# Kernel tuning notes

Measured on AMD Instinct MI355X. Metric: run time of the kernel, lower is better.

## Reference

```python
"""Hybrid decoder trunk: 4 pre-RMSNorm residual layers (YOCO-style dual path).

Layers 0..N_A-1 : chunked causal gMLP spatial-gating token mixer + causal ConvFFN.
After layer N_A-1: one shared K/V/forget-gate side computed from the residual stream.
Layers N_A..DEPTH-1 : forgetting attention (FoX) reading the shared K/V/forget-gate
                     cumulative sums, own query/output-gate projections, + ConvFFN.
Final RMSNorm.

Input  x: (BATCH, SEQ, D_MODEL) float32
Output  : (BATCH, SEQ, D_MODEL)
"""
import jax, jax.numpy as jnp
from jax import lax

D_MODEL = 2048
BATCH = 4
SEQ = 4096
DEPTH = 4

N_A = DEPTH // 2
N_B = DEPTH - N_A

CHUNK = 128
A_WIDTH = D_MODEL
A_GROUPS = 16
A_GROUP_DIM = A_WIDTH // A_GROUPS

N_HEADS = 16
HEAD_DIM = 128
ATT_WIDTH = N_HEADS * HEAD_DIM
Q_BLOCK = 128

FFN_DIM = 5632
CONV_W = 3

EPS = 1e-6


def rmsnorm(x, g):
    xf = x.astype(jnp.float32)
    r = lax.rsqrt(jnp.mean(xf * xf, axis=-1, keepdims=True) + EPS)
    return (xf * r).astype(x.dtype) * g


def chunked_gmlp(xn, w_in, v_norm, w_s, b_s, w_out):
    """u * (W_s v + b) with W_s a per-group causal (lower-triangular) CHUNK x CHUNK matrix."""
    B, S, _ = xn.shape
    z = jax.nn.gelu(xn @ w_in, approximate=False)
    u, v = jnp.split(z, 2, axis=-1)
    v = rmsnorm(v, v_norm)
    v = v.reshape(B, S // CHUNK, CHUNK, A_GROUPS, A_GROUP_DIM)
    causal = jnp.tril(jnp.ones((CHUNK, CHUNK), dtype=bool))
    w = jnp.where(causal[None], w_s, jnp.zeros_like(w_s))
    mixed = jnp.einsum('gts,bnsgc->bntgc', w, v) + b_s.T[:, :, None]
    gated = u * mixed.reshape(B, S, A_WIDTH)
    return gated @ w_out


def conv_ffn(xn, w_up, conv_w, conv_b, w_down):
    """up-projection -> causal depthwise conv (width 3) -> SiLU gate * value -> down."""
    S = xn.shape[1]
    h = xn @ w_up
    hp = jnp.pad(h, ((0, 0), (CONV_W - 1, 0), (0, 0)))
    h = sum(hp[:, k:k + S] * conv_w[k] for k in range(CONV_W)) + conv_b
    gate, val = jnp.split(h, 2, axis=-1)
    return (jax.nn.silu(gate) * val) @ w_down


def fox_shared_kv(h, kv_norm, w_kvf, b_f, k_norm):
    """Shared key side: keys (QK-normed), values, cumulative log forget gates."""
    B, S, _ = h.shape
    xn = rmsnorm(h, kv_norm)
    kvf = xn @ w_kvf
    k = kvf[..., :ATT_WIDTH].reshape(B, S, N_HEADS, HEAD_DIM)
    v = kvf[..., ATT_WIDTH:2 * ATT_WIDTH].reshape(B, S, N_HEADS, HEAD_DIM)
    f = kvf[..., 2 * ATT_WIDTH:] + b_f
    k = rmsnorm(k, k_norm).transpose(0, 2, 1, 3)
    v = v.transpose(0, 2, 1, 3)
    log_f = jax.nn.log_sigmoid(f.astype(jnp.float32))
    c = jnp.cumsum(log_f, axis=1).transpose(0, 2, 1)
    return k, v, c


def forgetting_attention(xn, w_qg, q_norm, w_out, k, v, c):
    """softmax(q.k/sqrt(d) + c[t] - c[s]) over s <= t, swept in 128-query blocks."""
    B, S, _ = xn.shape
    qg = xn @ w_qg
    q, g = jnp.split(qg, 2, axis=-1)
    q = rmsnorm(q.reshape(B, S, N_HEADS, HEAD_DIM), q_norm).transpose(0, 2, 1, 3)
    scale = HEAD_DIM ** -0.5
    outs = []
    for i in range(S // Q_BLOCK):
        lo, hi = i * Q_BLOCK, (i + 1) * Q_BLOCK
        qb = q[:, :, lo:hi]
        kb = k[:, :, :hi]
        vb = v[:, :, :hi]
        s = (jnp.einsum('bhqd,bhkd->bhqk', qb, kb).astype(jnp.float32) * scale
             + c[:, :, lo:hi, None] - c[:, :, None, :hi])
        mask = (lo + jnp.arange(Q_BLOCK))[:, None] >= jnp.arange(hi)[None, :]
        s = jnp.where(mask, s, -jnp.inf)
        p = jax.nn.softmax(s, axis=-1).astype(vb.dtype)
        outs.append(jnp.einsum('bhqk,bhkd->bhqd', p, vb))
    o = jnp.concatenate(outs, axis=2).transpose(0, 2, 1, 3).reshape(B, S, ATT_WIDTH)
    o = o * jax.nn.sigmoid(g)
    return o @ w_out


def setup_inputs(seed: int = 0) -> dict:
    key = jax.random.key(seed)
    ks = jax.random.split(key, 24)
    f32 = jnp.float32

    def nrm(k, shape, scale):
        return jax.random.normal(k, shape, f32) * scale

    def gain(k, shape):
        return 1.0 + 0.02 * jax.random.normal(k, shape, f32)

    return {
        "x": jax.random.normal(ks[0], (BATCH, SEQ, D_MODEL), f32),
        "a_norm": gain(ks[1], (N_A, D_MODEL)),
        "a_w_in": nrm(ks[2], (N_A, D_MODEL, 2 * A_WIDTH), D_MODEL ** -0.5),
        "a_v_norm": gain(ks[3], (N_A, A_WIDTH)),
        "a_w_s": nrm(ks[4], (N_A, A_GROUPS, CHUNK, CHUNK), 0.5 * CHUNK ** -0.5),
        "a_b_s": 1.0 + 0.1 * jax.random.normal(ks[5], (N_A, A_GROUPS, CHUNK), f32),
        "a_w_out": nrm(ks[6], (N_A, A_WIDTH, D_MODEL), A_WIDTH ** -0.5),
        "kv_norm": gain(ks[7], (D_MODEL,)),
        "w_kvf": nrm(ks[8], (D_MODEL, 2 * ATT_WIDTH + N_HEADS), D_MODEL ** -0.5),
        "b_f": jax.random.uniform(ks[9], (N_HEADS,), f32, 2.0, 5.0),
        "k_norm": gain(ks[10], (HEAD_DIM,)),
        "b_norm": gain(ks[11], (N_B, D_MODEL)),
        "b_w_qg": nrm(ks[12], (N_B, D_MODEL, 2 * ATT_WIDTH), D_MODEL ** -0.5),
        "q_norm": gain(ks[13], (N_B, HEAD_DIM)),
        "b_w_out": nrm(ks[14], (N_B, ATT_WIDTH, D_MODEL), ATT_WIDTH ** -0.5),
        "f_norm": gain(ks[15], (DEPTH, D_MODEL)),
        "f_w_up": nrm(ks[16], (DEPTH, D_MODEL, 2 * FFN_DIM), D_MODEL ** -0.5),
        "f_conv_w": jnp.zeros((DEPTH, CONV_W, 2 * FFN_DIM), f32).at[:, CONV_W - 1].set(1.0)
                    + nrm(ks[17], (DEPTH, CONV_W, 2 * FFN_DIM), 0.3),
        "f_conv_b": nrm(ks[18], (DEPTH, 2 * FFN_DIM), 0.01),
        "f_w_down": nrm(ks[19], (DEPTH, FFN_DIM, D_MODEL), FFN_DIM ** -0.5),
        "final_norm": gain(ks[20], (D_MODEL,)),
    }


def reference(x, a_norm, a_w_in, a_v_norm, a_w_s, a_b_s, a_w_out,
              kv_norm, w_kvf, b_f, k_norm,
              b_norm, b_w_qg, q_norm, b_w_out,
              f_norm, f_w_up, f_conv_w, f_conv_b, f_w_down, final_norm):
    h = x
    k_sh = v_sh = c_sh = None
    for l in range(DEPTH):
        if l < N_A:
            h = h + chunked_gmlp(rmsnorm(h, a_norm[l]), a_w_in[l], a_v_norm[l],
                                 a_w_s[l], a_b_s[l], a_w_out[l])
        else:
            j = l - N_A
            h = h + forgetting_attention(rmsnorm(h, b_norm[j]), b_w_qg[j], q_norm[j],
                                         b_w_out[j], k_sh, v_sh, c_sh)
        h = h + conv_ffn(rmsnorm(h, f_norm[l]), f_w_up[l], f_conv_w[l],
                         f_conv_b[l], f_w_down[l])
        if l == N_A - 1:
            k_sh, v_sh, c_sh = fox_shared_kv(h, kv_norm, w_kvf, b_f, k_norm)
    return rmsnorm(h, final_norm)
```

## Files before the change

kernel.hip:

```cpp
#include <hip/hip_runtime.h>
#include <hip/hip_cooperative_groups.h>
#include <hip/hip_bf16.h>
#include <cstdio>
#include <cstdint>
namespace cg = cooperative_groups;
__device__ __forceinline__ int opaque_tid() { int t = threadIdx.x; asm volatile("" : "+v"(t)); return t; }
namespace pg8 {
#define PG8_LAS __attribute__((address_space(3)))
typedef unsigned short bf16_t;
typedef short bf16x8 __attribute__((ext_vector_type(8)));
typedef float f32x4 __attribute__((ext_vector_type(4)));
typedef unsigned u32x4 __attribute__((ext_vector_type(4)));
constexpr int BM = 256, BK = 64, HALF = 128, HTB = HALF * BK * 2  , STAGE_BYTES = 8 * HTB, NXCD = 8, WGM = 8;

__host__ __device__ __forceinline__ int lds_byte(int r, int c) { const int st = (r >> 4) * 2 + (c >> 5), rr = r & 15, cc = c & 31, ob = rr * 64 + cc * 2; return st * 1024 + (ob ^ (((ob >> 9) & 1) << 5)); }
__host__ __device__ __forceinline__ void stage_rc(int b, int& R, int& C) { const int st = b / 1024, sb = b % 1024, swz = sb ^ (((sb >> 9) & 1) << 5); R = (st >> 1) * 16 + swz / 64; C = (st & 1) * 32 + (swz % 64) / 2; }
__host__ __device__ __forceinline__ int perm32(int rho) { const int n = rho >> 4, i = rho & 15; return 8 * (i >> 2) + 4 * n + (i & 3); }

struct Unit { int pm, pn; };
struct Gemm { const bf16_t* A; const bf16_t* Bt; int M, N, K; };

struct StaticOrder {
    int nM, nN, nwg, G, c;
    __host__ __device__ void init(int M, int N, int G_, int c_) { nM = M / BM; nN = N / BM; nwg = nM * nN; G = G_; c = c_; }
    __host__ __device__ bool next(int i, Unit& u) const {
        const long L = (long)i * G + c; if (L >= nwg) return false;
        int wgid = (int)L; { const int q = nwg / NXCD, r = nwg % NXCD, xcd = wgid % NXCD, off = wgid / NXCD; wgid = (xcd < r ? xcd * (q + 1) : r * (q + 1) + (xcd - r) * q) + off; }
        const int nig = WGM * nN, gid = wgid / nig, fm = gid * WGM, gsz = (nM - fm) < WGM ? (nM - fm) : WGM;
        u.pm = fm + ((wgid % nig) % gsz); u.pn = (wgid % nig) / gsz; return true;
    }
    __device__ __forceinline__ void a_ready(const Unit&) const {}
    __device__ __forceinline__ void done(const Unit&) const {}
};

__device__ __forceinline__ unsigned cvt_pk_bf16(float lo, float hi) { unsigned r; asm volatile("v_cvt_pk_bf16_f32 %0, %1, %2" : "=v"(r) : "v"(lo), "v"(hi)); return r; }
typedef float f32x2 __attribute__((ext_vector_type(2)));
__device__ __forceinline__ f32x2 gelu_pk(f32x2 v) {
    const f32x2 av = __builtin_elementwise_abs(v), d = av * 0.2316418882f + 1.0f;
    f32x2 t; t.x = __builtin_amdgcn_rcpf(d.x); t.y = __builtin_amdgcn_rcpf(d.y);
    f32x2 q = t * 0.5307027145f + (-0.7265760135f); q = q * t + 0.7107068705f; q = q * t + (-0.142248368f); q = q * t + 0.127414796f; q = q * t;
    const f32x2 s = (v * v) * (-0.72134752044f);
    f32x2 e; e.x = __builtin_amdgcn_exp2f(s.x); e.y = __builtin_amdgcn_exp2f(s.y);
    const f32x2 m = v * (q * e), r = v - m;
    f32x2 o; o.x = v.x < 0.f ? m.x : r.x; o.y = v.y < 0.f ? m.y : r.y; return o;
}
constexpr float RS_INV = 1.0f / 2048.0f, RS_EPS = 1e-6f;
template <int MODE, bool RSCALE> struct EpiBf {
    static constexpr bool PERM = true, AFTER_DRAIN = false;
    bf16_t* O; int ldc; int split_pn; float* ss; const float* rs;
    __device__ __forceinline__ void operator()(const f32x4 (&acc)[2][2][4][2], const Unit& u, int wr, int wc, int fr, int fq) const {
        const int row0 = u.pm * BM + wr * 64 + fr, col0 = u.pn * BM + wc * 32 + 8 * fq;
        const bool up = u.pn >= split_pn;
        float rr[2][4];
#pragma unroll
        for (int ai = 0; ai < 2; ++ai)
#pragma unroll
            for (int m = 0; m < 4; ++m) { rr[ai][m] = 1.f;
                if (RSCALE) { const f32x4* p = (const f32x4*)(rs + (size_t)(row0 + ai * HALF + m * 16) * 32 + fq * 8); const f32x4 a = p[0], b = p[1];
                    float t = ((a[0] + a[1]) + (a[2] + a[3])) + ((b[0] + b[1]) + (b[2] + b[3])); t += __shfl_xor(t, 16); t += __shfl_xor(t, 32); rr[ai][m] = 1.0f / sqrtf(t * RS_INV + RS_EPS); } }
#pragma unroll
        for (int ai = 0; ai < 2; ++ai)
#pragma unroll
            for (int m = 0; m < 4; ++m) { const int row = row0 + ai * HALF + m * 16; bf16_t* rowp = O + (size_t)row * ldc + col0; float s = 0.f;
#pragma unroll
                for (int bj = 0; bj < 2; ++bj) { f32x4 v0 = acc[ai][bj][m][0], v1 = acc[ai][bj][m][1];
                    if (RSCALE) { v0 = v0 * rr[ai][m]; v1 = v1 * rr[ai][m]; }
                    if (MODE == 1) { f32x2 a = gelu_pk((f32x2){v0[0], v0[1]}), b = gelu_pk((f32x2){v0[2], v0[3]}), c = gelu_pk((f32x2){v1[0], v1[1]}), d = gelu_pk((f32x2){v1[2], v1[3]});
                        v0 = (f32x4){a.x, a.y, b.x, b.y}; v1 = (f32x4){c.x, c.y, d.x, d.y};
                        s += (v0[0] * v0[0] + v0[1] * v0[1]) + (v0[2] * v0[2] + v0[3] * v0[3]) + (v1[0] * v1[0] + v1[1] * v1[1]) + (v1[2] * v1[2] + v1[3] * v1[3]); }
                    if (MODE == 2) { if (up) {
#pragma unroll
                        for (int e = 0; e < 4; ++e) { v0[e] = __builtin_amdgcn_rcpf(1.0f + __builtin_amdgcn_exp2f(-1.4426950408889634f * v0[e])); v1[e] = __builtin_amdgcn_rcpf(1.0f + __builtin_amdgcn_exp2f(-1.4426950408889634f * v1[e])); } } }
                    u32x4 w; w.x = cvt_pk_bf16(v0[0], v0[1]); w.y = cvt_pk_bf16(v0[2], v0[3]); w.z = cvt_pk_bf16(v1[0], v1[1]); w.w = cvt_pk_bf16(v1[2], v1[3]);
                    *(u32x4*)(rowp + bj * HALF) = w; }
                if (MODE == 1) { if (up) { s += __shfl_xor(s, 16); s += __shfl_xor(s, 32); if (fq == 0) ss[(size_t)row * 32 + (u.pn - split_pn) * 4 + wc] = s; } } }
    }
};
struct EpiRes {
    static constexpr bool PERM = true, AFTER_DRAIN = false;
    const float* base; float* out; bf16_t* hb; float* rss; int ldc;
    __device__ __forceinline__ void operator()(const f32x4 (&acc)[2][2][4][2], const Unit& u, int wr, int wc, int fr, int fq) const {
        const int row0 = u.pm * BM + wr * 64 + fr, col0 = u.pn * BM + wc * 32 + 8 * fq;
#pragma unroll
        for (int ai = 0; ai < 2; ++ai)
#pragma unroll
            for (int m = 0; m < 4; ++m) { const int row = row0 + ai * HALF + m * 16; const size_t off = (size_t)row * ldc + col0; f32x4 b[2][2]; float s = 0.f;
#pragma unroll
                for (int bj = 0; bj < 2; ++bj)
// ... 340 lines not shown
    if constexpr (F32) {
#pragma unroll
        for (int e = 8; e < 16; ++e) S.tq[e] = *(const f32x4*)QROW(e); SBAR(); }
#undef QROW
    pv_tile<0, SK>(o, vb0, pa0, pa1, pa2, pa3, ACT(even ? NT - 2 : NT - 1));
    if (even) { MASKT(pB0, pB1, NT - 1); partialSM(pB0, pB1, m_reg, mnB, alB); __syncthreads(); RESC(alB);
        finishSM(pB0, pB1, alB, l_reg, pa0, pa1, pa2, pa3); SBAR(); pv_tile<1, SK>(o, vb0, pa0, pa1, pa2, pa3, ACT(NT - 1)); }
    SBAR(); SEAM_K0();
    if (hi == 0) li_l[r32] = l_reg; asm volatile("s_waitcnt lgkmcnt(0)" ::: "memory");
    float rli[16];
#pragma unroll
    for (int r = 0; r < 16; ++r) rli[r] = __builtin_amdgcn_rcpf(li_l[crow(r, hi)]);
    TOut* Ow = cur.O + (size_t)(wid * QBLK) * LDO; const unsigned short* Gw = cur.G + (size_t)(wid * QBLK) * LDG;
#pragma unroll
    for (int r = 0; r < 16; ++r) { const int orow = crow(r, hi);
#pragma unroll
        for (int d0 = 0; d0 < 4; ++d0) { const float v = o[d0][r] * rli[r];
            if constexpr (same_t<TOut, float>::v) { Ow[(size_t)orow * LDO + d0 * 32 + r32] = v; }
            else { const float vn = __shfl_xor(v, 1);
                   if ((r32 & 1) == 0) { const unsigned g2 = *(const unsigned*)(Gw + (size_t)orow * LDG + d0 * 32 + r32);
                       *(unsigned*)(Ow + (size_t)orow * LDO + d0 * 32 + r32) = cvtpk(v * __uint_as_float(g2 << 16), vn * __uint_as_float(g2 & 0xffff0000u)); } } } }
    if constexpr (F32) {
#pragma unroll
        for (int d0 = 0; d0 < 8; ++d0) S.qr[d0] = pack8(S.tq[2 * d0], S.tq[2 * d0 + 1]); }
    __syncthreads();
#undef RESC
#undef KBASE
#undef ACT
#undef MASKT
#undef SEAM_K0
#undef HALF_STEP
}
#undef ROW
#undef VMW
#undef VMWN
#undef SLOAD_H
#undef SWRITE_HK
#undef SWRITE_HV
#undef SWRITE_H
#undef SLOAD_F
#undef SWRITE_KF
#undef SWRITE_VF

__host__ __device__ inline int swa_nx(int nqb, int nramp) { return (nramp + 1) / 2 + (nqb - nramp); }
struct SwaItem { int bh, qb0, qb1; };
__device__ __forceinline__ SwaItem swa_decode(int L, int nqb, int nx) {
    SwaItem it; const int xcd = L & 7, k = L >> 3, gi = k / nx, r = k - gi * nx;
    it.bh = gi * 8 + xcd; const int x = r;
    it.qb0 = x; it.qb1 = nqb - 1 - x;
    return it;
}
struct AttnT { const bf16* Q; const bf16* K; const bf16* V; bf16* O; const unsigned short* G; const unsigned long long* CA; };
__device__ __forceinline__ BlockRef<bf16, bf16> swa_ref(const SwaItem& it, int pass, const AttnT& T, int seq, int nh) {
    const int qb = pass ? it.qb1 : it.qb0, b = it.bh / nh, h = it.bh % nh; const size_t tok0 = (size_t)b * seq;
    BlockRef<bf16, bf16> r;
    r.Q = T.Q + (tok0 + (size_t)qb * QB) * LDQ + h * D; r.O = T.O + (tok0 + (size_t)qb * QB) * LDO + h * D; r.G = T.G + (tok0 + (size_t)qb * QB) * LDG + h * D;
    r.K = T.K + tok0 * LDK + h * D; r.V = T.V + tok0 * LDK + h * D; r.CA = T.CA + (size_t)it.bh * seq; r.P0 = qb * QB;
    return r;
}
__device__ __forceinline__ void attn_phase(char* lds, const AttnT& T, int nb, int nh, int seq) {
    const int W = 1 << 30, nqb = seq / QB, nx = nqb / 2, total = nx * nb * nh, stride = gridDim.x;
    int L = blockIdx.x; if (L >= total) return;
    SwaItem it = swa_decode(L, nqb, nx); int pass = 0;
    BlockRef<bf16, bf16> cur = swa_ref(it, 0, T, seq, nh);
    Seam<bf16> S;
    causal_swa_prime<bf16, bf16>(cur, W, lds, S);
    for (;;) {
        const bool more_pass = pass == 0 && it.qb1 != it.qb0, more_item = L + stride < total, last = !more_pass && !more_item;
        SwaItem itn = it; int passn = pass + 1, Ln = L;
        if (!more_pass) { passn = 0; Ln = more_item ? L + stride : L; itn = swa_decode(Ln, nqb, nx); }
        const BlockRef<bf16, bf16> nxt = last ? cur : swa_ref(itn, passn, T, seq, nh);
        causal_swa_block<bf16, bf16>(cur, nxt, seq, W, lds, S);
        if (last) break;
        cur = nxt; it = itn; pass = passn; L = Ln;
    }
}
#undef KSWZ
#undef SBAR
}
constexpr int DM = 2048, NB = 4, SEQ = 4096, MT = NB * SEQ, FF = 5632, FF2 = 2 * FF, NH = 16, HD = 128, CH = 128, NG = 16;
constexpr float EPS = 1e-6f;
constexpr int NWAVES = 8, NTHREADS = NWAVES * 64;
constexpr size_t MiB = 1u << 20;
constexpr size_t WS_VSS = 0;
constexpr size_t WS_LOGF = 1 * MiB;
constexpr size_t WS_CA = 2 * MiB;
constexpr size_t WS_WSB = 4 * MiB;
constexpr size_t WS_WF = 5 * MiB;
constexpr size_t WS_W_AIN = 6 * MiB;
constexpr size_t WS_W_AOUT = WS_W_AIN + 32 * MiB;
constexpr size_t WS_W_KV = WS_W_AOUT + 16 * MiB;
constexpr size_t WS_W_QG = WS_W_KV + 16 * MiB;
constexpr size_t WS_W_BOUT = WS_W_QG + 32 * MiB;
constexpr size_t WS_W_UP = WS_W_BOUT + 16 * MiB;
constexpr size_t WS_W_DN = WS_W_UP + 176 * MiB;
constexpr size_t WS_XN = WS_W_DN + 88 * MiB;
constexpr size_t WS_XN2 = WS_XN + 64 * MiB;
constexpr size_t WS_KV = WS_XN2 + 64 * MiB;
constexpr size_t WS_BIG = WS_KV + 128 * MiB;
constexpr size_t WS_ACT = WS_BIG + 352 * MiB;
constexpr size_t WS_SSP = WS_ACT + 176 * MiB;
constexpr size_t WS_END = WS_SSP + 2 * MiB;
constexpr int LDS_BYTES = 147456;

typedef unsigned short bf16_t;
typedef float f32x4 __attribute__((ext_vector_type(4)));
typedef unsigned u32x4 __attribute__((ext_vector_type(4)));
typedef unsigned u32x2 __attribute__((ext_vector_type(2)));
typedef short bf16x8 __attribute__((ext_vector_type(8)));
#define LAS __attribute__((address_space(3)))
__device__ __forceinline__ unsigned pk2(float lo, float hi) { return pg8::cvt_pk_bf16(lo, hi); }
__device__ __forceinline__ float bf_lo(unsigned w) { return __uint_as_float(w << 16); }
__device__ __forceinline__ float bf_hi(unsigned w) { return __uint_as_float(w & 0xffff0000u); }
__device__ __forceinline__ float wave_sum(float v) {
#pragma unroll
    for (int o = 1; o < 64; o <<= 1) v += __shfl_xor(v, o);
    return v;
}
struct Args { const float* in[21]; float* out; unsigned char* ws; };

__device__ __forceinline__ int up_row(int n) { return n < FF ? (n >> 7) * 256 + (n & 127) : ((n - FF) >> 7) * 256 + 128 + ((n - FF) & 127); }
constexpr int TR_LDS_PER_WAVE = 64 * 65 * 4;
__device__ __forceinline__ void transpose_item(const float* W, int K, int ld, int ncols, const float* gk, bf16_t* WT, int mode, LAS float* scr, int item, int lane) {
    const int nblk = ncols / 64, kb = item / nblk, nb = item % nblk, k0 = 64 * kb, n0 = 64 * nb, kr = lane >> 4, n4 = (lane & 15) * 4;
    f32x4 v[16];
#pragma unroll
    for (int i = 0; i < 16; ++i) v[i] = *(const f32x4*)(W + (size_t)(k0 + 4 * i + kr) * ld + n0 + n4);
#pragma unroll
    for (int i = 0; i < 16; ++i) { const int kk = 4 * i + kr; const float g = gk ? gk[k0 + kk] : 1.f; LAS float* d = scr + kk * 65 + n4; d[0] = v[i].x * g; d[1] = v[i].y * g; d[2] = v[i].z * g; d[3] = v[i].w * g; }
    asm volatile("s_waitcnt lgkmcnt(0)" ::: "memory");
    const int c = lane & 7; const int r0 = mode ? up_row(n0) : n0;
#pragma unroll
    for (int j = 0; j < 8; ++j) { const int n = (lane >> 3) + 8 * j; const LAS float* p = scr + (8 * c) * 65 + n;
        u32x4 o; o.x = pk2(p[0 * 65], p[1 * 65]); o.y = pk2(p[2 * 65], p[3 * 65]); o.z = pk2(p[4 * 65], p[5 * 65]); o.w = pk2(p[6 * 65], p[7 * 65]);
        *(u32x4*)(WT + (size_t)(r0 + n) * K + k0 + 8 * c) = o; }
    asm volatile("s_waitcnt lgkmcnt(0)" ::: "memory");
}
template <bool F32OUT>
__device__ __forceinline__ void norm_rows(const float* src, const float* g, void* dst, int gw, int NGW, int lane) {
    for (int m = gw; m < MT; m += NGW) {
        const f32x4* xr = (const f32x4*)(src + (size_t)m * DM) + lane; f32x4 v[8]; float s = 0.f;
#pragma unroll
        for (int j = 0; j < 8; ++j) { v[j] = xr[64 * j]; s += (v[j].x * v[j].x + v[j].y * v[j].y) + (v[j].z * v[j].z + v[j].w * v[j].w); }
        const float r = 1.0f / sqrtf(wave_sum(s) * (1.0f / DM) + EPS);
        const f32x4* gr = (const f32x4*)g + lane;
        if constexpr (F32OUT) { f32x4* o = (f32x4*)((float*)dst + (size_t)m * DM) + lane;
#pragma unroll
            for (int j = 0; j < 8; ++j) o[64 * j] = (v[j] * r) * gr[64 * j]; }
        else { u32x2* o = (u32x2*)((bf16_t*)dst + (size_t)m * DM) + lane;
#pragma unroll
            for (int j = 0; j < 8; ++j) { const f32x4 y = (v[j] * r) * gr[64 * j]; u32x2 w; w.x = pk2(y.x, y.y); w.y = pk2(y.z, y.w); o[64 * j] = w; } }
    }
}
__device__ __forceinline__ void headnorm_rows(bf16_t* buf, int ld, const float* gain, int gw, int NGW, int lane) {
    const f32x4 g0 = *(const f32x4*)(gain + (lane & 15) * 8), g1 = *(const f32x4*)(gain + (lane & 15) * 8 + 4);
    for (int m = gw; m < MT; m += NGW) {
        u32x4* p = (u32x4*)(buf + (size_t)m * ld) + lane; u32x4 w[4];
#pragma unroll
        for (int j = 0; j < 4; ++j) w[j] = p[64 * j];
#pragma unroll
        for (int j = 0; j < 4; ++j) {
            float x[8] = {bf_lo(w[j].x), bf_hi(w[j].x), bf_lo(w[j].y), bf_hi(w[j].y), bf_lo(w[j].z), bf_hi(w[j].z), bf_lo(w[j].w), bf_hi(w[j].w)};
            float s = 0.f;
#pragma unroll
            for (int e = 0; e < 8; ++e) s += x[e] * x[e];
            s += __shfl_xor(s, 1); s += __shfl_xor(s, 2); s += __shfl_xor(s, 4); s += __shfl_xor(s, 8);
            const float r = 1.0f / sqrtf(s * (1.0f / HD) + EPS);
            u32x4 o; o.x = pk2(x[0] * r * g0.x, x[1] * r * g0.y); o.y = pk2(x[2] * r * g0.z, x[3] * r * g0.w); o.z = pk2(x[4] * r * g1.x, x[5] * r * g1.y); o.w = pk2(x[6] * r * g1.z, x[7] * r * g1.w);
            p[64 * j] = o; }
    }
}
__device__ __forceinline__ void fgate_rows(const float* h, const bf16_t* wfh, const bf16_t* wfl, const float* bf, float* logf, int gw, int NGW, int lane) {
    const int fr = lane & 15, fq = lane >> 4;
    for (int rg = gw; rg < MT / 16; rg += NGW) {
        const float* hrow = h + (size_t)(rg * 16 + fr) * DM + 8 * fq; const bf16_t* wh = wfh + fr * DM + 8 * fq; const bf16_t* wl = wfl + fr * DM + 8 * fq;
        f32x4 acc = {0.f, 0.f, 0.f, 0.f}; float ssq = 0.f;
#pragma unroll 4
        for (int ks = 0; ks < DM / 32; ++ks) {
            const f32x4 a0 = *(const f32x4*)(hrow + 32 * ks), a1 = *(const f32x4*)(hrow + 32 * ks + 4);
            ssq += (a0.x * a0.x + a0.y * a0.y) + (a0.z * a0.z + a0.w * a0.w) + (a1.x * a1.x + a1.y * a1.y) + (a1.z * a1.z + a1.w * a1.w);
            u32x4 hi; hi.x = pk2(a0.x, a0.y); hi.y = pk2(a0.z, a0.w); hi.z = pk2(a1.x, a1.y); hi.w = pk2(a1.z, a1.w);
            u32x4 lo; lo.x = pk2(a0.x - bf_lo(hi.x), a0.y - bf_hi(hi.x)); lo.y = pk2(a0.z - bf_lo(hi.y), a0.w - bf_hi(hi.y)); lo.z = pk2(a1.x - bf_lo(hi.z), a1.y - bf_hi(hi.z)); lo.w = pk2(a1.z - bf_lo(hi.w), a1.w - bf_hi(hi.w));
            const bf16x8 whv = *(const bf16x8*)(wh + 32 * ks), wlv = *(const bf16x8*)(wl + 32 * ks);
            const bf16x8 hv = __builtin_bit_cast(bf16x8, hi), lv = __builtin_bit_cast(bf16x8, lo);
            acc = __builtin_amdgcn_mfma_f32_16x16x32_bf16(whv, hv, acc, 0, 0, 0);
            acc = __builtin_amdgcn_mfma_f32_16x16x32_bf16(wlv, hv, acc, 0, 0, 0);
            acc = __builtin_amdgcn_mfma_f32_16x16x32_bf16(whv, lv, acc, 0, 0, 0);
        }
        ssq += __shfl_xor(ssq, 16); ssq += __shfl_xor(ssq, 32);
        const float r = 1.0f / sqrtf(ssq * (1.0f / DM) + EPS);
        const f32x4 b = *(const f32x4*)(bf + 4 * fq); f32x4 o;
#pragma unroll
        for (int e = 0; e < 4; ++e) { const float f = acc[e] * r + b[e]; o[e] = fminf(f, 0.f) - log1pf(expf(-fabsf(f))); }
        *(f32x4*)(logf + (size_t)(rg * 16 + fr) * 16 + 4 * fq) = o;
    }
}
__device__ __forceinline__ void scan_seq(const float* logf, unsigned long long* CA, int seq, int lane) {
    const int b = seq >> 4, hh = seq & 15;
    const float* lf = logf + ((size_t)b * SEQ + (size_t)lane * 64) * 16 + hh;
    float v[64];
#pragma unroll
    for (int i = 0; i < 64; ++i) v[i] = lf[i * 16];
// ... 22 lines not shown
            for (int q = 0; q < 8; ++q) { const f32x4 v = p[q]; sq += (v.x + v.y) + (v.z + v.w); }
            rvs[t_] = 1.0f / sqrtf(sq * (1.0f / DM) + EPS); } }
        __syncthreads();
        bf16x8 vf[4];
#pragma unroll
        for (int ks = 0; ks < 4; ++ks) {
            const bf16_t* vp = Z + (size_t)(row0 + 32 * ks + 8 * fq) * 4096 + 2048 + cw + fr; float x[8];
#pragma unroll
            for (int i = 0; i < 8; ++i) x[i] = __uint_as_float((unsigned)vp[(size_t)i * 4096] << 16) * rvs[32 * ks + 8 * fq + i];
            u32x4 w; w.x = pk2(x[0], x[1]); w.y = pk2(x[2], x[3]); w.z = pk2(x[4], x[5]); w.w = pk2(x[6], x[7]); vf[ks] = __builtin_bit_cast(bf16x8, w);
        }
        f32x4 acc[8];
#pragma unroll
        for (int m = 0; m < 8; ++m) { acc[m] = (f32x4){0.f, 0.f, 0.f, 0.f};
#pragma unroll
            for (int ks = 0; ks < 4; ++ks) if (32 * ks <= 16 * m + 15) {
                const bf16x8 wf = *(const bf16x8*)(wsb + ((size_t)(g * 128 + 16 * m + fr) * 128 + 32 * ks + 8 * fq));
                acc[m] = __builtin_amdgcn_mfma_f32_16x16x32_bf16(vf[ks], wf, acc[m], 0, 0, 0); } }
        const f32x4 vn = *(const f32x4*)(vnorm + cw + 4 * fq);
#pragma unroll
        for (int m = 0; m < 8; ++m) { const int t = 16 * m + fr; const size_t row = (size_t)(row0 + t); const float bias = bs[g * 128 + t];
            const u32x2 uu = *(const u32x2*)(Z + row * 4096 + cw + 4 * fq);
            const float o0 = bf_lo(uu.x) * (acc[m][0] * vn[0] + bias), o1 = bf_hi(uu.x) * (acc[m][1] * vn[1] + bias), o2 = bf_lo(uu.y) * (acc[m][2] * vn[2] + bias), o3 = bf_hi(uu.y) * (acc[m][3] * vn[3] + bias);
            u32x2 w; w.x = pk2(o0, o1); w.y = pk2(o2, o3); *(u32x2*)(GATED + row * DM + cw + 4 * fq) = w; }
    }
}
__device__ __forceinline__ void conv_phase(const bf16_t* BIG, const float* cw, const float* cb, bf16_t* ACT) {
    constexpr int NQ = FF / 8, RS = 32, NTASK = NQ * (MT / RS);
    const int tid_ = opaque_tid();
    for (int T = blockIdx.x * NTHREADS + tid_; T < NTASK; T += gridDim.x * NTHREADS) {
        const int q = T % NQ, strip = T / NQ, j0 = 8 * q, pg = (q >> 4) * 256 + (q & 15) * 8, row0 = strip * RS;
        float wg[3][8], wv[3][8], bg[8], bv[8];
#pragma unroll
        for (int k = 0; k < 3; ++k)
#pragma unroll
            for (int e = 0; e < 8; ++e) { wg[k][e] = cw[(size_t)k * FF2 + j0 + e]; wv[k][e] = cw[(size_t)k * FF2 + FF + j0 + e]; }
#pragma unroll
        for (int e = 0; e < 8; ++e) { bg[e] = cb[j0 + e]; bv[e] = cb[FF + j0 + e]; }
        const bf16_t* src = BIG + (size_t)row0 * FF2 + pg; bf16_t* dst = ACT + (size_t)row0 * FF + j0;
        u32x4 g2 = {0u, 0u, 0u, 0u}, g1 = g2, v2 = g2, v1 = g2;
        if ((row0 & (SEQ - 1)) != 0) { g2 = *(const u32x4*)(src - 2 * (size_t)FF2); v2 = *(const u32x4*)(src - 2 * (size_t)FF2 + 128); g1 = *(const u32x4*)(src - (size_t)FF2); v1 = *(const u32x4*)(src - (size_t)FF2 + 128); }
        for (int i0 = 0; i0 < RS; i0 += 8) {
            u32x4 gc[8], vc[8];
#pragma unroll
            for (int i = 0; i < 8; ++i) { gc[i] = *(const u32x4*)(src + (size_t)(i0 + i) * FF2); vc[i] = *(const u32x4*)(src + (size_t)(i0 + i) * FF2 + 128); }
#pragma unroll
            for (int i = 0; i < 8; ++i) { u32x4 o;
#pragma unroll
                for (int p = 0; p < 4; ++p) {
                    const float ga = wg[0][2 * p] * bf_lo(g2[p]) + wg[1][2 * p] * bf_lo(g1[p]) + wg[2][2 * p] * bf_lo(gc[i][p]) + bg[2 * p];
                    const float gb = wg[0][2 * p + 1] * bf_hi(g2[p]) + wg[1][2 * p + 1] * bf_hi(g1[p]) + wg[2][2 * p + 1] * bf_hi(gc[i][p]) + bg[2 * p + 1];
                    const float va = wv[0][2 * p] * bf_lo(v2[p]) + wv[1][2 * p] * bf_lo(v1[p]) + wv[2][2 * p] * bf_lo(vc[i][p]) + bv[2 * p];
                    const float vb = wv[0][2 * p + 1] * bf_hi(v2[p]) + wv[1][2 * p + 1] * bf_hi(v1[p]) + wv[2][2 * p + 1] * bf_hi(vc[i][p]) + bv[2 * p + 1];
                    const float sa = ga * __builtin_amdgcn_rcpf(1.0f + __builtin_amdgcn_exp2f(-1.4426950408889634f * ga)), sb = gb * __builtin_amdgcn_rcpf(1.0f + __builtin_amdgcn_exp2f(-1.4426950408889634f * gb));
                    o[p] = pk2(sa * va, sb * vb); }
                *(u32x4*)(dst + (size_t)(i0 + i) * FF) = o; g2 = g1; g1 = gc[i]; v2 = v1; v1 = vc[i]; }
        }
    }
}

typedef const Args __attribute__((address_space(4))) CArgs;
__device__ __forceinline__ CArgs* kargs() { CArgs* p = (CArgs*)__builtin_amdgcn_kernarg_segment_ptr(); asm volatile("" : "+s"(p)); return p; }
#define PTRS \
    CArgs* ap_ = kargs(); unsigned char* ws = ap_->ws; float* h = ap_->out; (void)ws; (void)h; \
    const float* x = ap_->in[0]; const float* a_norm = ap_->in[1]; const float* a_w_in = ap_->in[2]; const float* a_v_norm = ap_->in[3]; const float* a_w_s = ap_->in[4]; const float* a_b_s = ap_->in[5]; \
    const float* a_w_out = ap_->in[6]; const float* kv_norm = ap_->in[7]; const float* w_kvf = ap_->in[8]; const float* b_f = ap_->in[9]; const float* k_norm = ap_->in[10]; const float* b_norm = ap_->in[11]; \
    const float* b_w_qg = ap_->in[12]; const float* q_norm = ap_->in[13]; const float* b_w_out = ap_->in[14]; const float* f_norm = ap_->in[15]; const float* f_w_up = ap_->in[16]; const float* f_conv_w = ap_->in[17]; \
    const float* f_conv_b = ap_->in[18]; const float* f_w_down = ap_->in[19]; const float* final_norm = ap_->in[20]; \
    (void)x; (void)a_norm; (void)a_w_in; (void)a_v_norm; (void)a_w_s; (void)a_b_s; (void)a_w_out; (void)kv_norm; (void)w_kvf; (void)b_f; (void)k_norm; (void)b_norm; (void)b_w_qg; (void)q_norm; (void)b_w_out; \
    (void)f_norm; (void)f_w_up; (void)f_conv_w; (void)f_conv_b; (void)f_w_down; (void)final_norm; \
    float* VSS = (float*)(ws + WS_SSP); float* LOGF = (float*)(ws + WS_LOGF); unsigned long long* CA = (unsigned long long*)(ws + WS_CA); \
    bf16_t* WSB = (bf16_t*)(ws + WS_WSB); bf16_t* WFH = (bf16_t*)(ws + WS_WF); bf16_t* WFL = WFH + 16 * DM; \
    bf16_t* W_AIN = (bf16_t*)(ws + WS_W_AIN); bf16_t* W_AOUT = (bf16_t*)(ws + WS_W_AOUT); bf16_t* W_KV = (bf16_t*)(ws + WS_W_KV); bf16_t* W_QG = (bf16_t*)(ws + WS_W_QG); \
    bf16_t* W_BOUT = (bf16_t*)(ws + WS_W_BOUT); bf16_t* W_UP = (bf16_t*)(ws + WS_W_UP); bf16_t* W_DN = (bf16_t*)(ws + WS_W_DN); \
    bf16_t* HB = (bf16_t*)(ws + WS_XN); float* RSS = (float*)(ws + WS_XN2); bf16_t* KVB = (bf16_t*)(ws + WS_KV); bf16_t* BIG = (bf16_t*)(ws + WS_BIG); bf16_t* ACT = (bf16_t*)(ws + WS_ACT); \
    (void)VSS; (void)LOGF; (void)CA; (void)WSB; (void)WFH; (void)WFL; (void)W_AIN; (void)W_AOUT; (void)W_KV; (void)W_QG; (void)W_BOUT; (void)W_UP; (void)W_DN; (void)HB; (void)RSS; (void)KVB; (void)BIG; (void)ACT;
typedef pg8::EpiBf<1, true> EPI_A1; typedef pg8::EpiBf<0, true> EPI_KV; typedef pg8::EpiBf<2, true> EPI_QG; typedef pg8::EpiBf<0, true> EPI_UP;
#define GEMM_PHASE(EPI, Aptr, Bptr, NN, KK, ...) do { pg8::Gemm g_{Aptr, Bptr, MT, NN, KK}; pg8::StaticOrder S_; S_.init(MT, NN, G, (int)blockIdx.x); EPI E_{__VA_ARGS__}; \
    pg8::gemm_phase<EPI, pg8::StaticOrder, true, true>(ldsp, g_, S_, E_); } while (0)

__global__ void __launch_bounds__(NTHREADS, 2) fwd_megakernel(Args a) {
    extern __shared__ __attribute__((aligned(16))) unsigned char lds[];
    cg::grid_group grid = cg::this_grid();
#define GSYNC() do { asm volatile("s_waitcnt vmcnt(0)" ::: "memory"); grid.sync(); } while (0)
    const int wave = __builtin_amdgcn_readfirstlane(threadIdx.x >> 6);
    const int G = gridDim.x, gw = blockIdx.x * NWAVES + wave, NGW = G * NWAVES;
    LAS unsigned char* ldsp = (LAS unsigned char*)lds;

    {
        PTRS
        const int tid = opaque_tid(), lane = tid & 63;
        const int gt = blockIdx.x * NTHREADS + tid, NGT = G * NTHREADS;
        for (int i = gt; i < 2 * NG * CH * CH / 8; i += NGT) {
            const int e0 = i * 8, s0 = e0 & 127, t = (e0 >> 7) & 127; const f32x4 w0 = *(const f32x4*)(a_w_s + e0), w1 = *(const f32x4*)(a_w_s + e0 + 4);
            float y[8] = {w0.x, w0.y, w0.z, w0.w, w1.x, w1.y, w1.z, w1.w};
#pragma unroll
            for (int e = 0; e < 8; ++e) if (s0 + e > t) y[e] = 0.f;
            u32x4 o; o.x = pk2(y[0], y[1]); o.y = pk2(y[2], y[3]); o.z = pk2(y[4], y[5]); o.w = pk2(y[6], y[7]); *(u32x4*)(WSB + e0) = o; }
        for (int i = gt; i < 16 * DM; i += NGT) { const int n = i / DM, k = i % DM; const float w = kv_norm[k] * w_kvf[(size_t)k * 4112 + 4096 + n];
            const unsigned hi = pk2(w, 0.f) & 0xffffu; WFH[i] = (bf16_t)hi; WFL[i] = (bf16_t)(pk2(w - bf_lo(hi), 0.f) & 0xffffu); }
        LAS float* scr = (LAS float*)(ldsp + wave * TR_LDS_PER_WAVE);
        for (int it = gw; it < 48128; it += NGW) {
            int r = it, K = DM, ld, ncols, mode = 0; const float* W; const float* g = nullptr; bf16_t* WT;
            if (r < 4096) { const int l = r >> 11; r &= 2047; W = a_w_in + (size_t)l * DM * 4096; g = a_norm + l * DM; WT = W_AIN + (size_t)l * 4096 * DM; ld = 4096; ncols = 4096; }
            else if ((r -= 4096) < 2048) { const int l = r >> 10; r &= 1023; W = a_w_out + (size_t)l * DM * DM; WT = W_AOUT + (size_t)l * DM * DM; ld = DM; ncols = DM; }
            else if ((r -= 2048) < 2048) { W = w_kvf; g = kv_norm; WT = W_KV; ld = 4112; ncols = 4096; }
            else if ((r -= 2048) < 4096) { const int l = r >> 11; r &= 2047; W = b_w_qg + (size_t)l * DM * 4096; g = b_norm + l * DM; WT = W_QG + (size_t)l * 4096 * DM; ld = 4096; ncols = 4096; }
            else if ((r -= 4096) < 2048) { const int l = r >> 10; r &= 1023; W = b_w_out + (size_t)l * DM * DM; WT = W_BOUT + (size_t)l * DM * DM; ld = DM; ncols = DM; }
            else if ((r -= 2048) < 22528) { const int l = r / 5632; r -= l * 5632; W = f_w_up + (size_t)l * DM * FF2; g = f_norm + l * DM; WT = W_UP + (size_t)l * FF2 * DM; ld = FF2; ncols = FF2; mode = 1; }
            else { r -= 22528; const int l = r / 2816; r -= l * 2816; W = f_w_down + (size_t)l * FF * DM; WT = W_DN + (size_t)l * DM * FF; K = FF; ld = DM; ncols = DM; }
            transpose_item(W, K, ld, ncols, g, WT, mode, scr, r, lane);
        }
        for (int m = gw; m < MT; m += NGW) {
            const f32x4* xr = (const f32x4*)(x + (size_t)m * DM) + lane; u32x2* o = (u32x2*)(HB + (size_t)m * DM) + lane; float sq = 0.f;
#pragma unroll
            for (int j = 0; j < 8; ++j) { const f32x4 v = xr[64 * j]; sq += (v.x * v.x + v.y * v.y) + (v.z * v.z + v.w * v.w); u32x2 w; w.x = pk2(v.x, v.y); w.y = pk2(v.z, v.w); o[64 * j] = w; }
            sq = wave_sum(sq); if (lane < 32) RSS[(size_t)m * 32 + lane] = lane == 0 ? sq : 0.f;
        }
    }
    GSYNC();

    for (int l = 0; l < 4; ++l) {
        if (l < 2) {
            { PTRS GEMM_PHASE(EPI_A1, HB, W_AIN + (size_t)l * 4096 * DM, 4096, DM, BIG, 4096, 8, VSS, RSS); }
            GSYNC();
            { PTRS const int lane = opaque_tid() & 63;
              spatial_phase(ldsp, BIG, VSS, WSB + (size_t)l * NG * CH * CH, a_v_norm + (size_t)l * DM, a_b_s + (size_t)l * NG * CH, ACT, wave, lane); }
            GSYNC();
        } else {
            const int j = l - 2;
            if (j == 0) { PTRS const int lane = opaque_tid() & 63; fgate_rows(h, WFH, WFL, b_f, LOGF, gw, NGW, lane);
                          GEMM_PHASE(EPI_KV, HB, W_KV, 4096, DM, KVB, 4096, 1 << 30, nullptr, RSS); }
            { PTRS GEMM_PHASE(EPI_QG, HB, W_QG + (size_t)j * 4096 * DM, 4096, DM, BIG, 4096, 8, nullptr, RSS); }
            GSYNC();
            { PTRS const int lane = opaque_tid() & 63;
              if (j == 0) { if (blockIdx.x < 8) scan_seq(LOGF, CA, blockIdx.x * 8 + wave, lane); headnorm_rows(KVB, 4096, k_norm, gw, NGW, lane); }
              headnorm_rows(BIG, 4096, q_norm + (size_t)j * HD, gw, NGW, lane); }
            GSYNC();
            { PTRS att::AttnT T{(const att::bf16*)BIG, (const att::bf16*)KVB, (const att::bf16*)(KVB + 2048), (att::bf16*)ACT, BIG + 2048, CA};
              att::attn_phase((char*)lds, T, NB, NH, SEQ); }
            GSYNC();
        }
        { PTRS const bf16_t* Wt = l < 2 ? W_AOUT + (size_t)l * DM * DM : W_BOUT + (size_t)(l - 2) * DM * DM;
          GEMM_PHASE(pg8::EpiRes, ACT, Wt, DM, DM, l == 0 ? x : (const float*)h, h, HB, RSS, DM); }
        GSYNC();
        { PTRS GEMM_PHASE(EPI_UP, HB, W_UP + (size_t)l * FF2 * DM, FF2, DM, BIG, FF2, 1 << 30, nullptr, RSS); }
        GSYNC();
        { PTRS conv_phase(BIG, f_conv_w + (size_t)l * 3 * FF2, f_conv_b + (size_t)l * FF2, ACT); }
        GSYNC();
        { PTRS GEMM_PHASE(pg8::EpiRes, ACT, W_DN + (size_t)l * DM * FF, DM, FF, h, h, HB, RSS, DM); }
        GSYNC();
    }
    { PTRS const int lane = opaque_tid() & 63; norm_rows<true>(h, final_norm, h, gw, NGW, lane); }
}

extern "C" void kernel_launch(void* const* d_in, const int* in_sizes, int n_in, void* d_out, int out_size, void* d_ws, size_t ws_size, hipStream_t stream) {
    static int grid = 0;
    if (grid == 0) {
        if (n_in != 21 || out_size != MT * DM || ws_size < WS_END) { fprintf(stderr, "kernel_launch: unexpected shapes (n_in %d out %d ws %zu, need ws >= %zu)\n", n_in, out_size, ws_size, (size_t)WS_END); grid = -1; return; }
        int dev = 0, cus = 0, per_cu = 0;
        (void)hipGetDevice(&dev); (void)hipDeviceGetAttribute(&cus, hipDeviceAttributeMultiprocessorCount, dev);
        (void)hipFuncSetAttribute((const void*)fwd_megakernel, hipFuncAttributeMaxDynamicSharedMemorySize, LDS_BYTES);
        (void)hipOccupancyMaxActiveBlocksPerMultiprocessor(&per_cu, (const void*)fwd_megakernel, NTHREADS, LDS_BYTES);
        if (per_cu < 1) { fprintf(stderr, "kernel_launch: occupancy query says %d blocks per CU\n", per_cu); per_cu = 1; }
        grid = cus * 1;
        (void)hipGetLastError();
    }
    if (grid < 0) return;
    Args a{};
    for (int i = 0; i < 21; ++i) a.in[i] = (const float*)d_in[i];
    a.out = (float*)d_out; a.ws = (unsigned char*)d_ws;
    void* args[] = {&a};
    hipError_t e = hipLaunchCooperativeKernel((const void*)fwd_megakernel, dim3(grid), dim3(NTHREADS), args, LDS_BYTES, stream);
    if (e != hipSuccess) fprintf(stderr, "cooperative launch failed: %s (grid %d)\n", hipGetErrorString(e), grid);
}
```

Baseline: 8.721 ms.

## Replace cooperative grid.sync with hierarchical per-XCD atomic barrier

Swaps the cooperative-groups grid barrier between phases for a custom two-level barrier. Blocks first arrive on a per-XCD counter, then one leader per XCD arrives on a top-level counter, and generation words release the waiters. The goal is to reduce cross-die atomic contention and latency on each of the many phase syncs. It adds a hipMemsetAsync before every launch to clear the barrier words, spin timeouts, and PROBE-gated duplicate phases used for timing experiments, which are disabled by default. Correctness depends on reading the XCC id register and on the memory fences being sufficient.

Result: faster. 8.290 ms (-4.9%).

```diff
diff --git a/kernel.hip b/kernel.hip
--- a/kernel.hip
+++ b/kernel.hip
@@ -4,6 +4,9 @@
 #include <cstdio>
 #include <cstdint>
 namespace cg = cooperative_groups;
+#ifndef PROBE
+#define PROBE 0
+#endif
 __device__ __forceinline__ int opaque_tid() { int t = threadIdx.x; asm volatile("" : "+v"(t)); return t; }
 namespace pg8 {
 #define PG8_LAS __attribute__((address_space(3)))
@@ -510,7 +513,7 @@
 constexpr float EPS = 1e-6f;
 constexpr int NWAVES = 8, NTHREADS = NWAVES * 64;
 constexpr size_t MiB = 1u << 20;
-constexpr size_t WS_VSS = 0;
+constexpr size_t WS_BAR = 0, BAR_ZERO_BYTES = 16384;
 constexpr size_t WS_LOGF = 1 * MiB;
 constexpr size_t WS_CA = 2 * MiB;
 constexpr size_t WS_WSB = 4 * MiB;
@@ -529,7 +532,7 @@
 constexpr size_t WS_ACT = WS_BIG + 352 * MiB;
 constexpr size_t WS_SSP = WS_ACT + 176 * MiB;
 constexpr size_t WS_END = WS_SSP + 2 * MiB;
-constexpr int LDS_BYTES = 147456;
+constexpr int LDS_BYTES = 147456, MISC_OFF = LDS_BYTES - 64;
 
 typedef unsigned short bf16_t;
 typedef float f32x4 __attribute__((ext_vector_type(4)));
@@ -546,6 +549,74 @@
     return v;
 }
 struct Args { const float* in[21]; float* out; unsigned char* ws; };
+#define XB_TMO      128
+#define XB_XCNT(j)  (256  + 64 * (j))
+#define XB_XSUB(j)  (1280 + 64 * (j))
+#define XB_XGEN(j)  (2304 + 64 * (j))
+#define XB_TOP      3328
+#define XB_TOPGEN   3392
+#define XCD_BAR_WORDS 3456
+#define XB_SPIN_CAP (1u << 18)
+
+__device__ __forceinline__ unsigned xb_ld(unsigned* p)              { return __hip_atomic_load(p, __ATOMIC_RELAXED, __HIP_MEMORY_SCOPE_AGENT); }
+__device__ __forceinline__ unsigned xb_add(unsigned* p, unsigned v) { return __hip_atomic_fetch_add(p, v, __ATOMIC_RELAXED, __HIP_MEMORY_SCOPE_AGENT); }
+__device__ __forceinline__ unsigned xb_xcc_id() { return (unsigned)__builtin_amdgcn_s_getreg((3 << 11) | 20) & 0xFu; }
+#define XB_SPIN(cond, bar) do { unsigned _sp = 0; while (cond) { __builtin_amdgcn_s_sleep(1); \
+    if ((++_sp & 255u) == 0u) { if (xb_ld(&(bar)[XB_TMO])) break; if (_sp > XB_SPIN_CAP) { atomicAdd(&(bar)[XB_TMO], 1u); break; } } } } while (0)
+
+struct XcdBarrier {
+    unsigned* bar; unsigned x;
+    volatile LAS unsigned* st;
+};
+
+__device__ __forceinline__ XcdBarrier xcd_barrier_post(unsigned* bar, volatile LAS unsigned* st) {
+    XcdBarrier b; b.bar = bar; b.x = xb_xcc_id(); b.st = st;
+    if (threadIdx.x == 0) (void)xb_add(&bar[XB_XCNT(b.x)], 1u);
+    return b;
+}
+__device__ __forceinline__ void xcd_barrier_complete(unsigned* bar, unsigned x, unsigned& nloc, unsigned& nx) {
+    const unsigned G = gridDim.x * gridDim.y * gridDim.z;
+    unsigned sum, cnt, mine, sp = 0u;
+    for (;;) {
+        sum = 0u; cnt = 0u; mine = 0u;
+#pragma unroll
+        for (unsigned j = 0; j < 16; ++j) { const unsigned c = xb_ld(&bar[XB_XCNT(j)]); sum += c; cnt += (c > 0u) ? 1u : 0u; mine = (j == x) ? c : mine; }
+        if (sum == G) break;
+        __builtin_amdgcn_s_sleep(1);
+        if ((++sp & 255u) == 0u) { if (xb_ld(&bar[XB_TMO])) break; if (sp > XB_SPIN_CAP) { atomicAdd(&bar[XB_TMO], 1u); break; } }
+    }
+    nloc = mine > 0u ? mine : 1u; nx = cnt > 0u ? cnt : 1u;
+}
+
+__device__ __forceinline__ void xcd_barrier(const XcdBarrier& b) {
+    asm volatile("s_waitcnt vmcnt(0)" ::: "memory");
+    __syncthreads();
+    if (threadIdx.x == 0) {
+        unsigned* bar = b.bar;
+        __builtin_amdgcn_s_waitcnt(0);
+        unsigned nloc = b.st[0], nx = b.st[1];
+        if (nloc == 0u) { xcd_barrier_complete(bar, b.x, nloc, nx); b.st[0] = nloc; b.st[1] = nx; }
+        const unsigned old = xb_add(&bar[XB_XSUB(b.x)], 1u);
+        const unsigned gen = old / nloc;
+        if (old + 1u == (gen + 1u) * nloc) {
+            __builtin_amdgcn_fence(__ATOMIC_RELEASE, "agent");
+            asm volatile("s_waitcnt vmcnt(0)" ::: "memory");
+            const unsigned og = xb_add(&bar[XB_TOP], 1u);
+            const unsigned tg = og / nx;
+            if (og + 1u == (tg + 1u) * nx) xb_add(&bar[XB_TOPGEN], 1u);
+            else XB_SPIN(xb_ld(&bar[XB_TOPGEN]) == tg, bar);
+            __builtin_amdgcn_fence(__ATOMIC_ACQUIRE, "agent");
+            xb_add(&bar[XB_XGEN(b.x)], 1u);
+            asm volatile("s_waitcnt vmcnt(0)" ::: "memory");
+        } else {
+            XB_SPIN(xb_ld(&bar[XB_XGEN(b.x)]) == gen, bar);
+            __builtin_amdgcn_fence(__ATOMIC_ACQUIRE, "agent");
+            asm volatile("s_waitcnt vmcnt(0)" ::: "memory");
+        }
+    }
+    __syncthreads();
+}
+
 
 __device__ __forceinline__ int up_row(int n) { return n < FF ? (n >> 7) * 256 + (n & 127) : ((n - FF) >> 7) * 256 + 128 + ((n - FF) & 127); }
 constexpr int TR_LDS_PER_WAVE = 64 * 65 * 4;
@@ -734,10 +805,14 @@
 __global__ void __launch_bounds__(NTHREADS, 2) fwd_megakernel(Args a) {
     extern __shared__ __attribute__((aligned(16))) unsigned char lds[];
     cg::grid_group grid = cg::this_grid();
-#define GSYNC() do { asm volatile("s_waitcnt vmcnt(0)" ::: "memory"); grid.sync(); } while (0)
+#define GSYNC_CG() do { asm volatile("s_waitcnt vmcnt(0)" ::: "memory"); grid.sync(); } while (0)
+#define GSYNC() xcd_barrier(xbar)
     const int wave = __builtin_amdgcn_readfirstlane(threadIdx.x >> 6);
     const int G = gridDim.x, gw = blockIdx.x * NWAVES + wave, NGW = G * NWAVES;
     LAS unsigned char* ldsp = (LAS unsigned char*)lds;
+    if (threadIdx.x < 16) ((LAS unsigned*)(ldsp + MISC_OFF))[threadIdx.x] = 0u;
+    __syncthreads();
+    const XcdBarrier xbar = xcd_barrier_post((unsigned*)(kargs()->ws + WS_BAR), (volatile LAS unsigned*)(ldsp + MISC_OFF));
 
     {
         PTRS
@@ -752,8 +827,8 @@
         for (int i = gt; i < 16 * DM; i += NGT) { const int n = i / DM, k = i % DM; const float w = kv_norm[k] * w_kvf[(size_t)k * 4112 + 4096 + n];
             const unsigned hi = pk2(w, 0.f) & 0xffffu; WFH[i] = (bf16_t)hi; WFL[i] = (bf16_t)(pk2(w - bf_lo(hi), 0.f) & 0xffffu); }
         LAS float* scr = (LAS float*)(ldsp + wave * TR_LDS_PER_WAVE);
-        for (int it = gw; it < 48128; it += NGW) {
-            int r = it, K = DM, ld, ncols, mode = 0; const float* W; const float* g = nullptr; bf16_t* WT;
+        for (int it = gw; it < 48128 * (PROBE == 4 ? 2 : 1); it += NGW) {
+            int r = it % 48128, K = DM, ld, ncols, mode = 0; const float* W; const float* g = nullptr; bf16_t* WT;
             if (r < 4096) { const int l = r >> 11; r &= 2047; W = a_w_in + (size_t)l * DM * 4096; g = a_norm + l * DM; WT = W_AIN + (size_t)l * 4096 * DM; ld = 4096; ncols = 4096; }
             else if ((r -= 4096) < 2048) { const int l = r >> 10; r &= 1023; W = a_w_out + (size_t)l * DM * DM; WT = W_AOUT + (size_t)l * DM * DM; ld = DM; ncols = DM; }
             else if ((r -= 2048) < 2048) { W = w_kvf; g = kv_norm; WT = W_KV; ld = 4112; ncols = 4096; }
@@ -770,14 +845,15 @@
             sq = wave_sum(sq); if (lane < 32) RSS[(size_t)m * 32 + lane] = lane == 0 ? sq : 0.f;
         }
     }
-    GSYNC();
+    GSYNC_CG();
 
     for (int l = 0; l < 4; ++l) {
         if (l < 2) {
             { PTRS GEMM_PHASE(EPI_A1, HB, W_AIN + (size_t)l * 4096 * DM, 4096, DM, BIG, 4096, 8, VSS, RSS); }
             GSYNC();
+            for (int rep_ = 0; rep_ < (PROBE == 6 ? 2 : 1); ++rep_) { if (rep_) GSYNC();
             { PTRS const int lane = opaque_tid() & 63;
-              spatial_phase(ldsp, BIG, VSS, WSB + (size_t)l * NG * CH * CH, a_v_norm + (size_t)l * DM, a_b_s + (size_t)l * NG * CH, ACT, wave, lane); }
+              spatial_phase(ldsp, BIG, VSS, WSB + (size_t)l * NG * CH * CH, a_v_norm + (size_t)l * DM, a_b_s + (size_t)l * NG * CH, ACT, wave, lane); } }
             GSYNC();
         } else {
             const int j = l - 2;
@@ -789,20 +865,32 @@
               if (j == 0) { if (blockIdx.x < 8) scan_seq(LOGF, CA, blockIdx.x * 8 + wave, lane); headnorm_rows(KVB, 4096, k_norm, gw, NGW, lane); }
               headnorm_rows(BIG, 4096, q_norm + (size_t)j * HD, gw, NGW, lane); }
             GSYNC();
+            for (int rep_ = 0; rep_ < (PROBE == 2 ? 2 : 1); ++rep_) {
             { PTRS att::AttnT T{(const att::bf16*)BIG, (const att::bf16*)KVB, (const att::bf16*)(KVB + 2048), (att::bf16*)ACT, BIG + 2048, CA};
               att::attn_phase((char*)lds, T, NB, NH, SEQ); }
-            GSYNC();
+            GSYNC(); }
         }
         { PTRS const bf16_t* Wt = l < 2 ? W_AOUT + (size_t)l * DM * DM : W_BOUT + (size_t)(l - 2) * DM * DM;
           GEMM_PHASE(pg8::EpiRes, ACT, Wt, DM, DM, l == 0 ? x : (const float*)h, h, HB, RSS, DM); }
         GSYNC();
         { PTRS GEMM_PHASE(EPI_UP, HB, W_UP + (size_t)l * FF2 * DM, FF2, DM, BIG, FF2, 1 << 30, nullptr, RSS); }
         GSYNC();
+#if PROBE == 1
+        { PTRS GEMM_PHASE(EPI_UP, HB, W_UP + (size_t)l * FF2 * DM, FF2, DM, BIG, FF2, 1 << 30, nullptr, RSS); }
+        GSYNC();
+#endif
         { PTRS conv_phase(BIG, f_conv_w + (size_t)l * 3 * FF2, f_conv_b + (size_t)l * FF2, ACT); }
         GSYNC();
+#if PROBE == 3
+        { PTRS conv_phase(BIG, f_conv_w + (size_t)l * 3 * FF2, f_conv_b + (size_t)l * FF2, ACT); }
+        GSYNC();
+#endif
         { PTRS GEMM_PHASE(pg8::EpiRes, ACT, W_DN + (size_t)l * DM * FF, DM, FF, h, h, HB, RSS, DM); }
         GSYNC();
     }
+#if PROBE == 7
+    for (int rep_ = 0; rep_ < 20; ++rep_) GSYNC();
+#endif
     { PTRS const int lane = opaque_tid() & 63; norm_rows<true>(h, final_norm, h, gw, NGW, lane); }
 }
 
@@ -819,6 +907,7 @@
         (void)hipGetLastError();
     }
     if (grid < 0) return;
+    (void)hipMemsetAsync((char*)d_ws + WS_BAR, 0, BAR_ZERO_BYTES, stream);
     Args a{};
     for (int i = 0; i < 21; ++i) a.in[i] = (const float*)d_in[i];
     a.out = (float*)d_out; a.ws = (unsigned char*)d_ws;
```
